# Kernel tuning notes

Hardware: AMD Instinct MI355X
Metric: run time of the kernel (lower is better)

The kernel has to match this reference:

```python
import jax, jax.numpy as jnp
from jax import lax
import numpy as np

D_MODEL = 1024
BATCH = 8
SEQ = 2048
DEPTH = 2

GRID_W = 64
CTX_LEN = 256
N_EVEN = (DEPTH + 1) // 2
N_ODD = DEPTH // 2

MLA_HEADS = 8
MLA_Q_RANK = 384
MLA_KV_RANK = 256
MLA_NOPE = 64
MLA_ROPE = 32
MLA_V = 64
MLA_QK = MLA_NOPE + MLA_ROPE
GQA_HEADS = 8
GQA_KV_HEADS = 2
GQA_DIM = 64
EVEN_SPLITS = (MLA_Q_RANK, MLA_KV_RANK, MLA_ROPE, GQA_HEADS * GQA_DIM,
               GQA_KV_HEADS * GQA_DIM, GQA_KV_HEADS * GQA_DIM)
EVEN_IN = sum(EVEN_SPLITS)
EVEN_MIX = MLA_HEADS * MLA_V + GQA_HEADS * GQA_DIM
MLSTM_HEADS = 8
MLSTM_QK = 64
MLSTM_V = 128
MLSTM_CONV = 3
MLSTM_CHUNK = 64
ODD_SPLITS = (2 * MLSTM_HEADS * MLSTM_QK, MLSTM_HEADS * MLSTM_V, MLSTM_HEADS * MLSTM_V, 4 * MLSTM_HEADS)
ODD_IN = sum(ODD_SPLITS)
D_FF = 2816
FFN_CONV = 3

Q_BLOCK = 128
ROPE_THETA = 10000.0
EPS = 1e-6


def rmsnorm(x, g):
    xf = x.astype(jnp.float32)
    y = xf * lax.rsqrt(jnp.mean(xf * xf, axis=-1, keepdims=True) + EPS)
    return (y * g.astype(jnp.float32)).astype(x.dtype)


def modulate(h, shift, scale):
    return h * (1 + scale) + shift


def split_cols(p, sizes):
    return jnp.split(p, np.cumsum(sizes)[:-1].tolist(), axis=-1)


def dwconv(x, w, b):
    width, T = w.shape[0], x.shape[1]
    left = (width - 1) // 2
    xp = jnp.pad(x, ((0, 0), (left, width - 1 - left), (0, 0)))
    return sum(xp[:, j:j + T] * w[j] for j in range(width)) + b


def axial_rope_tables(n_tokens, rot_dim):
    rows = n_tokens // GRID_W
    row = jnp.repeat(jnp.arange(rows), GRID_W).astype(jnp.float32)
    col = jnp.tile(jnp.arange(GRID_W), rows).astype(jnp.float32)
    n_freq = rot_dim // 4
    inv = ROPE_THETA ** (-jnp.arange(n_freq, dtype=jnp.float32) / n_freq)
    a_r, a_c = row[:, None] * inv, col[:, None] * inv
    ang = jnp.concatenate([a_r, a_r, a_c, a_c], axis=-1)
    return jnp.cos(ang), jnp.sin(ang)


def apply_rope(x, cos, sin):
    a1, a2, b1, b2 = jnp.split(x, 4, axis=-1)
    rot = jnp.concatenate([-a2, a1, -b2, b1], axis=-1)
    shape = (1, x.shape[1]) + (1,) * (x.ndim - 3) + (x.shape[-1],)
    return x * cos.reshape(shape).astype(x.dtype) + rot * sin.reshape(shape).astype(x.dtype)


def attend(q, k, v):
    B, T, G, R, dk = q.shape
    nb = T // Q_BLOCK
    scale = dk ** -0.5
    qb = jnp.moveaxis(q.reshape(B, nb, Q_BLOCK, G, R, dk), 1, 0)

    def block(qi):
        s = jnp.einsum('bqgrd,bsgd->bgrqs', qi, k).astype(jnp.float32) * scale
        p = jax.nn.softmax(s, axis=-1).astype(v.dtype)
        return jnp.einsum('bgrqs,bsgd->bqgrd', p, v)

    out = lax.map(block, qb)
    return jnp.moveaxis(out, 0, 1).reshape(B, T, G, R, v.shape[-1])


def mla_q(cq, g_qa, w_qb, g_q, rope):
    B, T, _ = cq.shape
    q = jnp.dot(rmsnorm(cq, g_qa), w_qb).reshape(B, T, MLA_HEADS, MLA_QK)
    q = rmsnorm(q, g_q)
    if rope is not None:
        q = jnp.concatenate([q[..., :MLA_NOPE], apply_rope(q[..., MLA_NOPE:], *rope)], axis=-1)
    return q[:, :, :, None, :]


def mla_kv(ckv, k_rope, g_kva, w_kvb, g_k, rope):
    B, T, _ = ckv.shape
    kv = jnp.dot(rmsnorm(ckv, g_kva), w_kvb).reshape(B, T, MLA_HEADS, MLA_NOPE + MLA_V)
    k_nope, v = kv[..., :MLA_NOPE], kv[..., MLA_NOPE:]
    k_pe = jnp.broadcast_to(k_rope[:, :, None, :], (B, T, MLA_HEADS, MLA_ROPE))
    k = rmsnorm(jnp.concatenate([k_nope, k_pe], axis=-1), g_k)
    if rope is not None:
        k = jnp.concatenate([k[..., :MLA_NOPE], apply_rope(k[..., MLA_NOPE:], *rope)], axis=-1)
    return k, v


def gqa_q(q, g_q, rope):
    B, T, _ = q.shape
    q = rmsnorm(q.reshape(B, T, GQA_HEADS, GQA_DIM), g_q)
    if rope is not None:
        q = apply_rope(q, *rope)
    return q.reshape(B, T, GQA_KV_HEADS, GQA_HEADS // GQA_KV_HEADS, GQA_DIM)


def gqa_kv(k, v, g_k, rope):
    B, T, _ = k.shape
    k = rmsnorm(k.reshape(B, T, GQA_KV_HEADS, GQA_DIM), g_k)
    if rope is not None:
        k = apply_rope(k, *rope)
    return k, v.reshape(B, T, GQA_KV_HEADS, GQA_DIM)


def even_mixer(h_lat, h_ctx, w_in, g_qa, w_qb, g_kva, w_kvb, g_mq, g_mk, g_gq, g_gk, w_out,
               rope_mla, rope_gqa, need_ctx_out):
    cq_l, ckv_l, kr_l, gq_l, gk_l, gv_l = split_cols(jnp.dot(h_lat, w_in), EVEN_SPLITS)
    cq_c, ckv_c, kr_c, gq_c, gk_c, gv_c = split_cols(jnp.dot(h_ctx, w_in), EVEN_SPLITS)
    ka_c, va_c = mla_kv(ckv_c, kr_c, g_kva, w_kvb, g_mk, None)
    ka_l, va_l = mla_kv(ckv_l, kr_l, g_kva, w_kvb, g_mk, rope_mla)
    kb_c, vb_c = gqa_kv(gk_c, gv_c, g_gk, None)
    kb_l, vb_l = gqa_kv(gk_l, gv_l, g_gk, rope_gqa)
    ka, va = jnp.concatenate([ka_c, ka_l], axis=1), jnp.concatenate([va_c, va_l], axis=1)
    kb, vb = jnp.concatenate([kb_c, kb_l], axis=1), jnp.concatenate([vb_c, vb_l], axis=1)

    def merge(o_a, o_b):
        B, T = o_a.shape[:2]
        return jnp.dot(jnp.concatenate([o_a.reshape(B, T, -1), o_b.reshape(B, T, -1)], axis=-1), w_out)

    out_lat = merge(attend(mla_q(cq_l, g_qa, w_qb, g_mq, rope_mla), ka, va),
                    attend(gqa_q(gq_l, g_gq, rope_gqa), kb, vb))
    out_ctx = None
    if need_ctx_out:
        out_ctx = merge(attend(mla_q(cq_c, g_qa, w_qb, g_mq, None), ka_c, va_c),
                        attend(gqa_q(gq_c, g_gq, None), kb_c, vb_c))
    return out_lat, out_ctx


def mlstm_inputs(h, w_in, conv_w, conv_b, gate_b):
    B, T, _ = h.shape
    qk, v, o, g = split_cols(jnp.dot(h, w_in), ODD_SPLITS)
    q, k = jnp.split(jax.nn.silu(dwconv(qk, conv_w, conv_b)), 2, axis=-1)

    def heads(t, d):
        return jnp.swapaxes(t.reshape(B, T, MLSTM_HEADS, d), 1, 2).astype(jnp.float32)

    g = (g + gate_b).astype(jnp.float32).reshape(B, T, 4, MLSTM_HEADS)
    g = jnp.transpose(g, (2, 0, 3, 1))
    gates = (g[0], jax.nn.log_sigmoid(g[1]), g[2], jax.nn.log_sigmoid(g[3]))
    return heads(q, MLSTM_QK), heads(k, MLSTM_QK) * MLSTM_QK ** -0.5, heads(v, MLSTM_V), o, gates


def mlstm_state_update(state, k, v, log_i, b):
    C, n, m = state
    b_last = b[..., -1]
    a = b_last[..., None] - b + log_i
    m_new = jnp.maximum(b_last + m, jnp.max(a, axis=-1))
    decay = jnp.exp(b_last + m - m_new)
    w = jnp.exp(a - m_new[..., None])
    C_new = decay[..., None, None] * C + jnp.einsum('bhs,bhsv,bhsd->bhvd', w, v, k)
    n_new = decay[..., None] * n + jnp.einsum('bhs,bhsd->bhd', w, k)
    return (C_new, n_new, m_new)


def mlstm_chunkwise(q, k, v, log_i, log_f, state0):
    B, H, T, dk = q.shape
    dv = v.shape[-1]
    L = MLSTM_CHUNK
    nc = T // L
    lower = jnp.tril(jnp.ones((L, L), dtype=bool))

    def chunks(t):
        return jnp.moveaxis(t.reshape((B, H, nc, L) + t.shape[3:]), 2, 0)

    def step(state, inp):
        C, n, m = state
        qc, kc, vc, ic, fc = inp
        b = jnp.cumsum(fc, axis=-1)
        logw = jnp.where(lower, b[..., :, None] - b[..., None, :] + ic[..., None, :], -jnp.inf)
        log_inter = b + m[..., None]
        m_t = jnp.maximum(log_inter, jnp.max(logw, axis=-1))
        w_inter = jnp.exp(log_inter - m_t)
        s = jnp.einsum('bhtd,bhsd->bhts', qc, kc) * jnp.exp(logw - m_t[..., None])
        num = w_inter[..., None] * jnp.einsum('bhvd,bhtd->bhtv', C, qc) + jnp.einsum('bhts,bhsv->bhtv', s, vc)
        den = w_inter * jnp.einsum('bhd,bhtd->bht', n, qc) + jnp.sum(s, axis=-1)
        h = num / jnp.maximum(jnp.abs(den), jnp.exp(-m_t))[..., None]
        return mlstm_state_update(state, kc, vc, ic, b), h

    state, h = lax.scan(step, state0, (chunks(q), chunks(k), chunks(v), chunks(log_i), chunks(log_f)))
    return jnp.moveaxis(h, 0, 2).reshape(B, H, T, dv), state


def mlstm_direction(q_l, k_l, v_l, li_l, lf_l, q_c, k_c, v_c, li_c, lf_c, need_ctx_out):
    B, H = q_l.shape[:2]
    state0 = (jnp.zeros((B, H, MLSTM_V, MLSTM_QK), jnp.float32),
              jnp.zeros((B, H, MLSTM_QK), jnp.float32),
              jnp.zeros((B, H), jnp.float32))
    if need_ctx_out:
        h_c, state_c = mlstm_chunkwise(q_c, k_c, v_c, li_c, lf_c, state0)
    else:
        h_c = None
        state_c = mlstm_state_update(state0, k_c, v_c, li_c, jnp.cumsum(lf_c, axis=-1))
    h_l, _ = mlstm_chunkwise(q_l, k_l, v_l, li_l, lf_l, state_c)
    return h_l, h_c


def odd_mixer(h_lat, h_ctx, w_in, conv_w, conv_b, gate_b, out_g, w_out, need_ctx_out):
    q_l, k_l, v_l, o_l, g_l = mlstm_inputs(h_lat, w_in, conv_w, conv_b, gate_b)
    q_c, k_c, v_c, o_c, g_c = mlstm_inputs(h_ctx, w_in, conv_w, conv_b, gate_b)

    def rev(t):
        return jnp.flip(t, axis=2)

    hf_l, hf_c = mlstm_direction(q_l, k_l, v_l, g_l[0], g_l[1], q_c, k_c, v_c, g_c[0], g_c[1], need_ctx_out)
    hb_l, hb_c = mlstm_direction(rev(q_l), rev(k_l), rev(v_l), rev(g_l[2]), rev(g_l[3]),
                                 rev(q_c), rev(k_c), rev(v_c), rev(g_c[2]), rev(g_c[3]), need_ctx_out)

    def readout(hf, hb, o):
        h = jnp.swapaxes(hf + rev(hb), 1, 2)
        B, T = h.shape[:2]
        h = rmsnorm(h, out_g).reshape(B, T, -1).astype(o.dtype)
        return jnp.dot(h * jax.nn.sigmoid(o), w_out)

    out_lat = readout(hf_l, hb_l, o_l)
    out_ctx = readout(hf_c, hb_c, o_c) if need_ctx_out else None
    return out_lat, out_ctx


def conv_ffn(h, w_up, conv_w, conv_b, w_down):
    gate, val = jnp.split(jnp.dot(h, w_up), 2, axis=-1)
    return jnp.dot(jax.nn.silu(dwconv(gate, conv_w, conv_b)) * val, w_down)


def setup_inputs(seed: int = 0) -> dict:
    key = jax.random.key(seed)
    keys = jax.random.split(key, 40)
    counter = iter(range(40))
    D = D_MODEL

    def nrm(shape, scale):
        return jax.random.normal(keys[next(counter)], shape, jnp.float32) * scale

    def gain(shape):
        return 1.0 + nrm(shape, 0.05)
# ... rest of the reference not shown
```

## Files before the change

### kernel.hip

```cpp
#include <hip/hip_runtime.h>
#include <hip/hip_cooperative_groups.h>
#include <cstdio>
namespace cg = cooperative_groups;

typedef unsigned short bf16_t;
using bf16x8 = __attribute__((ext_vector_type(8))) short;
using f32x16 = __attribute__((ext_vector_type(16))) float;
using f32x4 = __attribute__((ext_vector_type(4))) float;
#define DI __device__ __forceinline__
#define MFMA(a, b, c) __builtin_amdgcn_mfma_f32_32x32x16_bf16((a), (b), (c), 0, 0, 0)
#define MFMA16(a, b, c) __builtin_amdgcn_mfma_f32_16x16x32_bf16((a), (b), (c), 0, 0, 0)
#define LDS_BARRIER() do { asm volatile("s_waitcnt lgkmcnt(0)" ::: "memory"); __builtin_amdgcn_s_barrier(); asm volatile("" ::: "memory"); } while (0)
#define TID ((int)(threadIdx.x & 255))
#define HBI ((int)(threadIdx.x >> 8))

constexpr float EPSF = 1e-6f;
constexpr float LOG2E = 1.4426950408889634f;
constexpr int NTHREADS = 512;
constexpr int HB_SMEM = 73728;
constexpr int SMEM_ALL = 2 * HB_SMEM;
constexpr int GP = 72;
constexpr int CP = 132;
constexpr int ROWSS_OFF = 67584;

// ... 285 lines not shown
    __syncthreads();
#pragma unroll
    for (int j = 0; j < 8; ++j) {
        const int c = tid + 256 * j, n = c >> 4, kc = c & 15;
        const unsigned* s32 = (const unsigned*)(T + n * 130 + kc * 8);
        uint4 o; o.x = s32[0]; o.y = s32[1]; o.z = s32[2]; o.w = s32[3];
        *(uint4*)(dst + (size_t)(tn * 128 + n) * K + k0 + kc * 8) = o;
    }
    __syncthreads();
}

DI void mod_item(const Params& p, int item, char* smem) {
    const int tid = TID, lane = tid & 63, w = tid >> 6, hl = lane >> 5, cl = lane & 31;
    const int l = item / 192, n0 = (item % 192) * 32;
    float* sl = (float*)smem;
    for (int i = tid; i < 9216; i += 256) {
        int rr = i >> 10, k = i & 1023;
        float cv = rr < 8 ? p.c[rr * 1024 + k] : p.c_ctx[k];
        sl[i] = cv / (1.f + expf(-cv));
    }
    __syncthreads();
    float acc[9];
#pragma unroll
    for (int q = 0; q < 9; ++q) acc[q] = 0.f;
    const float* wp = p.ada_w + (size_t)l * 1024 * 6144 + n0 + cl;
#pragma unroll 16
    for (int kk = 0; kk < 128; ++kk) {
        const int k = w * 256 + 2 * kk + hl;
        float wv = wp[(size_t)k * 6144];
#pragma unroll
        for (int q = 0; q < 9; ++q) acc[q] += sl[q * 1024 + k] * wv;
    }
    float* red = (float*)(smem + 36864);
#pragma unroll
    for (int q = 0; q < 9; ++q) red[((w * 2 + hl) * 9 + q) * 32 + cl] = acc[q];
    __syncthreads();
    float* MOD = (float*)(p.ws + OFF_MOD);
    for (int i = tid; i < 288; i += 256) {
        int q = i >> 5, ln = i & 31;
        float sacc = 0.f;
#pragma unroll
        for (int u = 0; u < 8; ++u) sacc += red[(u * 9 + q) * 32 + ln];
        sacc += p.ada_b[l * 6144 + n0 + ln];
        MOD[(size_t)(l * 9 + q) * 6144 + n0 + ln] = sacc;
    }
    __syncthreads();
}

DI void sincos_d(double x, float& s, float& c) {
    const double TWO_PI = 6.283185307179586476925;
    double t = x / TWO_PI;
    t -= rint(t);
    double y = t * TWO_PI, y2 = y * y;
    double sv = y, cv = 1.0, ts = y, tc = 1.0;
#pragma unroll 1
    for (int k = 1; k <= 14; ++k) {
        tc *= -y2 / (double)((2 * k - 1) * (2 * k));
        ts *= -y2 / (double)((2 * k) * (2 * k + 1));
        cv += tc; sv += ts;
    }
    s = (float)sv; c = (float)cv;
}

DI void rope_tables(const Params& p) {
    float* TG = (float*)(p.ws + OFF_TABG);
    float* TM = (float*)(p.ws + OFF_TABM);
    for (int i = TID; i < 1024; i += 256) {
        int v = i >> 4, f = i & 15;
        float inv = exp2f(-(float)f / 16.f * 13.287712379549449f);
        float ang = (float)v * inv, s, c;
        sincos_d((double)ang, s, c);
        TG[i] = c; TG[1024 + i] = s;
    }
    for (int i = TID; i < 512; i += 256) {
        int v = i >> 3, f = i & 7;
        float inv = exp2f(-(float)f / 8.f * 13.287712379549449f);
        float ang = (float)v * inv, s, c;
        sincos_d((double)ang, s, c);
        TM[i] = c; TM[512 + i] = s;
    }
}

constexpr int NW = 10;
constexpr int N_WT = 8 * 12 + 3 * 8 + 2 * 8 + 8 * 8 + 8 * 44 + 22 * 8 + 8 * 44 + 22 * 8 + 8 * 26 + 8 * 8;
constexpr int N_MOD = 384;
constexpr int N_P0 = N_MOD + N_WT;
static_assert(N_P0 % 2 == 0 && N_MOD % 2 == 0, "phase 0 items are dealt to half-block pairs");

DI void phase0(const Params& p, char* smem_all) {
    char* smem = smem_all + HBI * HB_SMEM;
    if (blockIdx.x == gridDim.x - 1) {
        if (HBI == 0) rope_tables(p);
        else { for (int i = TID; i < 512; i += 256) ((uint4*)(p.ws + OFF_ZROW))[i] = make_uint4(0, 0, 0, 0); }
    }
    for (int it0 = blockIdx.x * 2; it0 < N_P0; it0 += gridDim.x * 2) {
        const int item = it0 + HBI;
        if (item < N_MOD) { mod_item(p, item, smem); continue; }
        int t = item - N_MOD;
        int wi = 0;
        int cnt[NW] = {8 * 12, 3 * 8, 2 * 8, 8 * 8, 8 * 44, 22 * 8, 8 * 44, 22 * 8, 8 * 26, 8 * 8};
#pragma unroll
        for (int i = 0; i < NW - 1; ++i) { if (wi == i && t >= cnt[i]) { t -= cnt[i]; wi = i + 1; } }
        const float* src; const float* g = nullptr; bf16_t* dst; int K, Nsrc, ntn, mode;
        switch (wi) {
            case 0: src = p.att_w_in; dst = (bf16_t*)(p.ws + OFF_WT_IN0); K = 1024; Nsrc = 1440; ntn = 12; mode = 1; break;
            case 1: src = p.mla_w_qb; g = p.mla_qa_g; dst = (bf16_t*)(p.ws + OFF_WT_QB); K = 384; Nsrc = 768; ntn = 8; mode = 2; break;
            case 2: src = p.mla_w_kvb; g = p.mla_kva_g; dst = (bf16_t*)(p.ws + OFF_WT_KVB); K = 256; Nsrc = 1024; ntn = 8; mode = 0; break;
            case 3: src = p.att_w_out; dst = (bf16_t*)(p.ws + OFF_WT_OUT0); K = 1024; Nsrc = 1024; ntn = 8; mode = 0; break;
            case 4: src = p.ffn_w_up; dst = (bf16_t*)(p.ws + OFF_WT_UP0); K = 1024; Nsrc = 5632; ntn = 44; mode = 3; break;
            case 5: src = p.ffn_w_down; dst = (bf16_t*)(p.ws + OFF_WT_DOWN0); K = 2816; Nsrc = 1024; ntn = 8; mode = 0; break;
            case 6: src = p.ffn_w_up + 1024ull * 5632; dst = (bf16_t*)(p.ws + OFF_WT_UP1); K = 1024; Nsrc = 5632; ntn = 44; mode = 3; break;
            case 7: src = p.ffn_w_down + 2816ull * 1024; dst = (bf16_t*)(p.ws + OFF_WT_DOWN1); K = 2816; Nsrc = 1024; ntn = 8; mode = 0; break;
            case 8: src = p.ml_w_in; dst = (bf16_t*)(p.ws + OFF_WT_IN1); K = 1024; Nsrc = 3104; ntn = 26; mode = 0; break;
            default: src = p.ml_w_out; dst = (bf16_t*)(p.ws + OFF_WT_OUT1); K = 1024; Nsrc = 1024; ntn = 8; mode = 0; break;
        }
        const int tn = t % ntn, tk = t / ntn;
        wtile(src, Nsrc, g, dst, K, tk * 128, tn, mode, smem);
    }
}

DI void norm_row_ptrs(int row, const float* srcLat, const float* srcCtx, const float* mod, int shift_idx, const float*& src, const float*& sh) {
    int mb;
    if (row < 16384) { src = srcLat + (size_t)row * 1024; mb = row >> 11; }
    else { src = srcCtx + (size_t)(row - 16384) * 1024; mb = 8; }
    sh = mod + (size_t)mb * 6144 + shift_idx * 1024;
}
DI void norm_row_finish(const float4 (&v)[4], float ss, const float* g, const float* sh, bf16_t* dst, int lane) {
#pragma unroll
    for (int o = 32; o >= 1; o >>= 1) ss += __shfl_xor(ss, o);
    const float rstd = rsqrtf(ss * (1.f / 1024.f) + EPSF);
    const float* sc = sh + 1024;
#pragma unroll
    for (int j = 0; j < 4; ++j) {
        const int c = j * 256 + lane * 4;
        const float4 gv = *(const float4*)(g + c), shv = *(const float4*)(sh + c), scv = *(const float4*)(sc + c);
        const float o0 = v[j].x * rstd * gv.x * (1.f + scv.x) + shv.x;
        const float o1 = v[j].y * rstd * gv.y * (1.f + scv.y) + shv.y;
        const float o2 = v[j].z * rstd * gv.z * (1.f + scv.z) + shv.z;
        const float o3 = v[j].w * rstd * gv.w * (1.f + scv.w) + shv.w;
        uint2 o; o.x = pack2(o0, o1); o.y = pack2(o2, o3);
        *(uint2*)(dst + c) = o;
    }
}
DI void phase_norm(const Params& p, const float* srcLat, const float* srcCtx, const float* g, const float* mod, int shift_idx, int nrows) {
    const int lane = threadIdx.x & 63, w = threadIdx.x >> 6;
    bf16_t* H = (bf16_t*)(p.ws + OFF_H);
    for (int row = (blockIdx.x * 8 + w) * 2; row < nrows; row += gridDim.x * 16) {
        const float *srcA, *shA, *srcB, *shB;
        norm_row_ptrs(row, srcLat, srcCtx, mod, shift_idx, srcA, shA);
        norm_row_ptrs(row + 1, srcLat, srcCtx, mod, shift_idx, srcB, shB);
        float4 va[4], vb[4];
        float sa = 0.f, sb = 0.f;
#pragma unroll
        for (int j = 0; j < 4; ++j) { va[j] = *(const float4*)(srcA + j * 256 + lane * 4); vb[j] = *(const float4*)(srcB + j * 256 + lane * 4); }
#pragma unroll
        for (int j = 0; j < 4; ++j) { sa += va[j].x * va[j].x + va[j].y * va[j].y + va[j].z * va[j].z + va[j].w * va[j].w; sb += vb[j].x * vb[j].x + vb[j].y * vb[j].y + vb[j].z * vb[j].z + vb[j].w * vb[j].w; }
        norm_row_finish(va, sa, g, shA, H + (size_t)row * 1024, lane);
        norm_row_finish(vb, sb, g, shB, H + (size_t)(row + 1) * 1024, lane);
    }
}

template <int Q>
DI void rope_apply(float* v, const float* tab, int rw, int cl) {
#pragma unroll
    for (int f = 0; f < Q; ++f) {
        float cr = tab[rw * Q + f], sr = tab[64 * Q + rw * Q + f], cc = tab[cl * Q + f], sc = tab[64 * Q + cl * Q + f];
        float a1 = v[f], a2 = v[Q + f], b1 = v[2 * Q + f], b2 = v[3 * Q + f];
        v[f] = a1 * cr - a2 * sr; v[Q + f] = a2 * cr + a1 * sr;
        v[2 * Q + f] = b1 * cc - b2 * sc; v[3 * Q + f] = b2 * cc + b1 * sc;
    }
}

DI void phase_inproj0(const Params& p, char* smem_all) {
    const bf16_t* H = (const bf16_t*)(p.ws + OFF_H);
    const bf16_t* W = (const bf16_t*)(p.ws + OFF_WT_IN0);
    const float* TG = (const float*)(p.ws + OFF_TABG);
    for (int id = blockIdx.x; id < 72 * 6; id += gridDim.x) {
        const int nt2 = id / 72, mt2 = id % 72;
        auto epi = [&](const float* Cs, int si, int sj, int tid) {
            const int nt = 2 * nt2 + sj, m0 = (2 * mt2 + si) * 128;
            int b, t0; bool lat; row_info(m0, b, t0, lat);
            const int s0 = lat ? 256 + t0 : t0;
            if (nt < 5) {
                const int row = tid & 127, half = tid >> 7;
                const float4* cp = (const float4*)(Cs + row * CP + half * 64);
                float ss = 0.f;
#pragma unroll
                for (int i = 0; i < 16; ++i) { float4 f = cp[i]; ss += f.x * f.x + f.y * f.y + f.z * f.z + f.w * f.w; }
                const float rstd = rsqrtf(ss * (1.f / 64.f) + EPSF);
                const float* g = nt < 4 ? p.gqa_q_g : p.gqa_k_g;
                const float osc = nt < 4 ? 0.125f * LOG2E : 1.f;
                bf16_t* dst;
                if (nt < 4) dst = (bf16_t*)(p.ws + OFF_QG) + ((size_t)(b * 2304 + s0 + row) * 8 + nt * 2 + half) * 64;
                else dst = (bf16_t*)(p.ws + OFF_KG) + ((size_t)(b * 2304 + s0 + row) * 2 + half) * 64;
                const int t = t0 + row;
#pragma unroll 1
                for (int hh = 0; hh < 2; ++hh) {
                    float v[32];
#pragma unroll
                    for (int i = 0; i < 8; ++i) { float4 f = cp[hh * 8 + i]; const float4 gv = *(const float4*)(g + hh * 32 + 4 * i);
                        v[4 * i] = f.x * rstd * gv.x; v[4 * i + 1] = f.y * rstd * gv.y; v[4 * i + 2] = f.z * rstd * gv.z; v[4 * i + 3] = f.w * rstd * gv.w; }
// ... 224 lines not shown
#pragma unroll
            for (int i = 0; i < 16; ++i) { mx = fmaxf(mx, s[0][i]); mx = fmaxf(mx, s[1][i]); }
            mx = fmaxf(mx, __shfl_xor(mx, 32));
            if (__any(mx > 8.f)) {
                const float d = fmaxf(mx, 0.f);
                const float alpha = __builtin_amdgcn_exp2f(-d);
                l *= alpha;
#pragma unroll
                for (int i = 0; i < 16; ++i) { o[0][i] *= alpha; o[1][i] *= alpha; s[0][i] -= d; s[1][i] -= d; }
                m += d;
            }
            float ps = 0.f;
#pragma unroll
            for (int kk = 0; kk < 2; ++kk)
#pragma unroll
                for (int i = 0; i < 16; ++i) { float pv = __builtin_amdgcn_exp2f(s[kk][i]); s[kk][i] = pv; ps += pv; }
            l += ps;
#pragma unroll
            for (int kk = 0; kk < 2; ++kk)
#pragma unroll
                for (int s2 = 0; s2 < 2; ++s2) {
                    const bf16x8 pb = pack_frag(s[kk][8 * s2 + 0], s[kk][8 * s2 + 1], s[kk][8 * s2 + 2], s[kk][8 * s2 + 3], s[kk][8 * s2 + 4], s[kk][8 * s2 + 5], s[kk][8 * s2 + 6], s[kk][8 * s2 + 7]);
#pragma unroll
                    for (int dt = 0; dt < 2; ++dt) {
                        const bf16_t* vp = Vs + (dt * 32 + r) * VP + kk * 32 + 16 * s2 + 4 * h;
                        uint2 lo = *(const uint2*)vp, hi = *(const uint2*)(vp + 8);
                        uint4 vu; vu.x = lo.x; vu.y = lo.y; vu.z = hi.x; vu.w = hi.y;
                        o[dt] = MFMA(__builtin_bit_cast(bf16x8, vu), pb, o[dt]);
                    }
                }
        }
        if (kt + 2 < nkt) ASWRITE(b, 0)
        if (kt + 4 < nkt) AGLOAD(b, (kt + 4) * 64)
        LDS_BARRIER();
    }
#undef AGLOAD
#undef ASWRITE
    l += __shfl_xor(l, 32);
    const float inv = 1.f / l;
    bf16_t* Os = (bf16_t*)smem_os + (size_t)w * 32 * 72;
#pragma unroll
    for (int dt = 0; dt < 2; ++dt)
#pragma unroll
        for (int g = 0; g < 4; ++g) {
            uint2 u; u.x = pack2(o[dt][4 * g] * inv, o[dt][4 * g + 1] * inv); u.y = pack2(o[dt][4 * g + 2] * inv, o[dt][4 * g + 3] * inv);
            *(uint2*)(Os + r * 72 + dt * 32 + 8 * g + 4 * h) = u;
        }
    __syncthreads();
#pragma unroll
    for (int j = 0; j < 4; ++j) {
        int c = lane + 64 * j, row = c >> 3, cc = c & 7;
        uint4 u = *(const uint4*)(Os + row * 72 + cc * 8);
        *(uint4*)(Odst + (size_t)(w * 32 + row) * 1024 + cc * 8) = u;
    }
    __syncthreads();
}

DI void phase_attn(const Params& p, char* smem_all) {
    char* smem = smem_all;
    char* smem_os = smem_all + 65536 + HBI * 20480;
    bf16_t* O = (bf16_t*)(p.ws + OFF_H);
    for (int it0 = blockIdx.x * 2; it0 < 2304; it0 += gridDim.x * 2) {
        const int item = it0 + HBI;
        int b, kind, hq, qb, nkeys, sq0, orow;
        if (item < 2048) { qb = item & 15; hq = (item >> 4) & 7; kind = (item >> 7) & 1; b = item >> 8; sq0 = 256 + qb * 128; nkeys = 2304; orow = b * 2048 + qb * 128; }
        else { int it = item - 2048; qb = it & 1; hq = (it >> 1) & 7; kind = (it >> 4) & 1; b = it >> 5; sq0 = qb * 128; nkeys = 256; orow = 16384 + b * 256 + qb * 128; }
        bf16_t* od = O + (size_t)orow * 1024 + kind * 512 + hq * 64;
        if (kind == 0) {
            const bf16_t* Q = (const bf16_t*)(p.ws + OFF_QM) + ((size_t)(b * 2304 + sq0) * 8 + hq) * 96;
            const bf16_t* K = (const bf16_t*)(p.ws + OFF_KM) + ((size_t)(b * 2304) * 8 + hq) * 96;
            const bf16_t* VT = (const bf16_t*)(p.ws + OFF_VMT) + (size_t)(b * 8 + hq) * 64 * 2304;
            attn_body<96>(Q, 768, K, 768, VT, nkeys, od, smem, smem_os);
        } else {
            const int kvh = hq >> 2;
            const bf16_t* Q = (const bf16_t*)(p.ws + OFF_QG) + ((size_t)(b * 2304 + sq0) * 8 + hq) * 64;
            const bf16_t* K = (const bf16_t*)(p.ws + OFF_KG) + ((size_t)(b * 2304) * 2 + kvh) * 64;
            const bf16_t* VT = (const bf16_t*)(p.ws + OFF_VGT) + (size_t)(b * 2 + kvh) * 64 * 2304;
            attn_body<64>(Q, 512, K, 128, VT, nkeys, od, smem, smem_os);
        }
    }
}

DI void phase_proj_resid(const Params& p, const bf16_t* A, int K, const bf16_t* W, const float* mod, int gate_idx,
                         const float* srcLat, const float* srcCtx, float* dstLat, float* dstCtx, int mtiles2, bool ctx_small, char* smem_all) {
    for (int id = blockIdx.x; id < mtiles2 * 4; id += gridDim.x) {
        const int nt2 = id / mtiles2, mt2 = id % mtiles2;
        auto epi = [&](const float* Cs, int si, int sj, int tid) {
            const int nt = 2 * nt2 + sj, m0 = (2 * mt2 + si) * 128;
            const float* src; float* dst; int mb;
            if (m0 < 16384) { src = srcLat + (size_t)m0 * 1024; dst = dstLat + (size_t)m0 * 1024; mb = m0 >> 11; }
            else { src = srcCtx + (size_t)(m0 - 16384) * 1024; dst = dstCtx + (size_t)(m0 - 16384) * 1024; mb = 8; }
            epi_resid(Cs, src + nt * 128, dst + nt * 128, mod + (size_t)mb * 6144 + gate_idx * 1024 + nt * 128, tid);
        };
        const int r0 = g_row(0), r1 = g_row(1), r2 = g_row(2), r3 = g_row(3);
        const bf16_t* Ab = A + (size_t)mt2 * 256 * K;
        const bf16_t* Bb = W + (size_t)nt2 * 256 * K;
        gemm256(p.ws, Ab + (size_t)r0 * K + g_chunk(r0) * 8, Ab + (size_t)r1 * K + g_chunk(r1) * 8, Ab + (size_t)r2 * K + g_chunk(r2) * 8, Ab + (size_t)r3 * K + g_chunk(r3) * 8,
                Bb + (size_t)b_perm(r0) * K + g_chunk(r0) * 8, Bb + (size_t)b_perm(r1) * K + g_chunk(r1) * 8, Bb + (size_t)b_perm(r2) * K + g_chunk(r2) * 8, Bb + (size_t)b_perm(r3) * K + g_chunk(r3) * 8,
                K, smem_all, epi);
    }
    if (ctx_small) {
        for (int hq = blockIdx.x; hq < 64; hq += gridDim.x) {
            const int mt2 = 64 + (hq >> 3), nt = hq & 7;
            auto epi = [&](const float* Cs, int si, int, int tid) {
                const int m0 = (2 * mt2 + si) * 128 - 16384;
                epi_resid(Cs, srcCtx + (size_t)m0 * 1024 + nt * 128, dstCtx + (size_t)m0 * 1024 + nt * 128, mod + (size_t)8 * 6144 + gate_idx * 1024 + nt * 128, tid);
            };
            const int r0 = g_row(0), r1 = g_row(1), r2 = g_row(2), r3 = g_row(3);
            const bf16_t* Ab = A + (size_t)mt2 * 256 * K;
            const bf16_t* Bb = W + (size_t)nt * 128 * K;
            gemm256<0>(p.ws, Ab + (size_t)r0 * K + g_chunk(r0) * 8, Ab + (size_t)r1 * K + g_chunk(r1) * 8, Ab + (size_t)r2 * K + g_chunk(r2) * 8, Ab + (size_t)r3 * K + g_chunk(r3) * 8,
                       Bb + (size_t)b_perm(r0) * K + g_chunk(r0) * 8, Bb + (size_t)b_perm(r1) * K + g_chunk(r1) * 8, Bb + (size_t)b_perm(r2) * K + g_chunk(r2) * 8, Bb + (size_t)b_perm(r3) * K + g_chunk(r3) * 8,
                       K, smem_all, epi);
        }
    }
}

DI float4 conv4(float4 w0, float4 w1, float4 w2, float4 bb, float4 gm, float4 g0, float4 gp, float4 v) {
    float4 o;
    o.x = siluf_(w0.x * gm.x + w1.x * g0.x + w2.x * gp.x + bb.x) * v.x;
    o.y = siluf_(w0.y * gm.y + w1.y * g0.y + w2.y * gp.y + bb.y) * v.y;
    o.z = siluf_(w0.z * gm.z + w1.z * g0.z + w2.z * gp.z + bb.z) * v.z;
    o.w = siluf_(w0.w * gm.w + w1.w * g0.w + w2.w * gp.w + bb.w) * v.w;
    return o;
}
DI void halo_info(int mt, int& base, int& T, int& tstart) {
    int ti;
    if (mt < 136) { base = (mt / 17) * 2048; T = 2048; ti = mt % 17; }
    else { int q = mt - 136; base = 16384 + (q / 3) * 256; T = 256; ti = q % 3; }
    tstart = 126 * ti - 1;
}
DI const bf16_t* halo_ptr(const bf16_t* H, const bf16_t* Z, int mt2, int row) {
    int base, T, tstart; halo_info(2 * mt2 + (row >> 7), base, T, tstart);
    const int t = tstart + (row & 127);
    return (t >= 0 && t < T) ? H + (size_t)(base + t) * 1024 + g_chunk(row) * 8 : Z;
}
DI void phase_ffn_up(const Params& p, const bf16_t* W, const float* convw, const float* convb, int mtiles2, char* smem_all) {
    const bf16_t* H = (const bf16_t*)(p.ws + OFF_H);
    const bf16_t* Z = (const bf16_t*)(p.ws + OFF_ZROW);
    bf16_t* ACT = (bf16_t*)(p.ws + OFF_ACT);
    for (int id = blockIdx.x; id < mtiles2 * 22; id += gridDim.x) {
        const int nt2 = id / mtiles2, mt2 = id % mtiles2;
        auto epi = [&](const float* Cs, int si, int sj, int tid) {
            const int nt = 2 * nt2 + sj;
            int base, T, tstart; halo_info(2 * mt2 + si, base, T, tstart);
            const int cc = tid & 7;
            const int cg0 = nt * 64 + cc * 8;
            const float4 w0a = *(const float4*)(convw + cg0), w0b = *(const float4*)(convw + cg0 + 4);
            const float4 w1a = *(const float4*)(convw + 2816 + cg0), w1b = *(const float4*)(convw + 2816 + cg0 + 4);
            const float4 w2a = *(const float4*)(convw + 5632 + cg0), w2b = *(const float4*)(convw + 5632 + cg0 + 4);
            const float4 bba = *(const float4*)(convb + cg0), bbb = *(const float4*)(convb + cg0 + 4);
#pragma unroll
            for (int j = 0; j < 4; ++j) {
                const int rr = (tid >> 3) + 32 * j, t = tstart + rr;
                if (rr >= 1 && rr <= 126 && t < T) {
                    const float4* a = (const float4*)(Cs + (rr - 1) * CP + cc * 8);
                    const float4* bq = (const float4*)(Cs + rr * CP + cc * 8);
                    const float4* c = (const float4*)(Cs + (rr + 1) * CP + cc * 8);
                    const float4* d = (const float4*)(Cs + rr * CP + 64 + cc * 8);
                    const float4 oa = conv4(w0a, w1a, w2a, bba, a[0], bq[0], c[0], d[0]);
                    const float4 ob = conv4(w0b, w1b, w2b, bbb, a[1], bq[1], c[1], d[1]);
                    uint4 u; u.x = pack2(oa.x, oa.y); u.y = pack2(oa.z, oa.w); u.z = pack2(ob.x, ob.y); u.w = pack2(ob.z, ob.w);
                    *(uint4*)(ACT + (size_t)(base + t) * 2816 + cg0) = u;
                }
            }
        };
        const int r0 = g_row(0), r1 = g_row(1), r2 = g_row(2), r3 = g_row(3);
        const bf16_t* Bb = W + (size_t)nt2 * 256 * 1024;
        gemm256(p.ws, halo_ptr(H, Z, mt2, r0), halo_ptr(H, Z, mt2, r1), halo_ptr(H, Z, mt2, r2), halo_ptr(H, Z, mt2, r3),
                Bb + (size_t)b_perm(r0) * 1024 + g_chunk(r0) * 8, Bb + (size_t)b_perm(r1) * 1024 + g_chunk(r1) * 8, Bb + (size_t)b_perm(r2) * 1024 + g_chunk(r2) * 8, Bb + (size_t)b_perm(r3) * 1024 + g_chunk(r3) * 8,
                1024, smem_all, epi);
    }
}

DI void inproj1_epi(const Params& p, const float* Cs, int nt, int m0, int tid) {
    if (nt < 8) epi_store_bf16(Cs, (bf16_t*)(p.ws + OFF_QKRAW) + (size_t)m0 * 1024 + nt * 128, 1024, tid);
    else if (nt < 16) epi_store_bf16(Cs, (bf16_t*)(p.ws + OFF_V1) + (size_t)m0 * 1024 + (nt - 8) * 128, 1024, tid);
    else if (nt < 24) epi_store_bf16(Cs, (bf16_t*)(p.ws + OFF_OG) + (size_t)m0 * 1024 + (nt - 16) * 128, 1024, tid);
    else if (nt == 24) {
        const int row = tid >> 1, half = tid & 1;
        float* dst = (float*)(p.ws + OFF_GATES) + (size_t)(m0 + row) * 32 + half * 16;
#pragma unroll 4
        for (int i = 0; i < 16; ++i) {
            int c = half * 16 + i;
            float v = Cs[row * CP + c] + p.ml_gate_b[c];
            if (c & 8) v = logsigmoidf_(v);
            dst[i] = v;
        }
    }
}
DI void inproj1_tile_of(int f, int& nt2, int& mt2) { if (f < 576) { nt2 = f / 72; mt2 = f % 72; } else { const int g = f - 576; nt2 = 8 + g / 64; mt2 = g % 64; } }
DI void phase_inproj1(const Params& p, char* smem_all) {
    const bf16_t* H = (const bf16_t*)(p.ws + OFF_H);
    const bf16_t* W = (const bf16_t*)(p.ws + OFF_WT_IN1);
    const int G = gridDim.x, nfr = 832 / G, rem = 832 - nfr * G, nhalf = 2 * rem + 72;
    const int r0 = g_row(0), r1 = g_row(1), r2 = g_row(2), r3 = g_row(3);
#define IN1_ARGS p.ws, Ab + (size_t)r0 * 1024 + g_chunk(r0) * 8, Ab + (size_t)r1 * 1024 + g_chunk(r1) * 8, Ab + (size_t)r2 * 1024 + g_chunk(r2) * 8, Ab + (size_t)r3 * 1024 + g_chunk(r3) * 8, \
                Bb + (size_t)b_perm(r0) * 1024 + g_chunk(r0) * 8, Bb + (size_t)b_perm(r1) * 1024 + g_chunk(r1) * 8, Bb + (size_t)b_perm(r2) * 1024 + g_chunk(r2) * 8, Bb + (size_t)b_perm(r3) * 1024 + g_chunk(r3) * 8, \
// ... 297 lines not shown
__device__ __forceinline__ unsigned xb_ld(unsigned* p)              { return __hip_atomic_load(p, __ATOMIC_RELAXED, __HIP_MEMORY_SCOPE_AGENT); }
__device__ __forceinline__ unsigned xb_add(unsigned* p, unsigned v) { return __hip_atomic_fetch_add(p, v, __ATOMIC_RELAXED, __HIP_MEMORY_SCOPE_AGENT); }
__device__ __forceinline__ unsigned xb_xcc_id() { return (unsigned)__builtin_amdgcn_s_getreg((3 << 11) | 20) & 0xFu; }
#define XB_SPIN(cond, bar) do { unsigned _sp = 0; while (cond) { __builtin_amdgcn_s_sleep(1); \
    if ((++_sp & 255u) == 0u) { if (xb_ld(&(bar)[XB_TMO])) break; if (_sp > XB_SPIN_CAP) { atomicAdd(&(bar)[XB_TMO], 1u); break; } } } } while (0)

struct XcdBarrier {
    unsigned* bar; unsigned x;
    volatile LAS unsigned* st;
};

__device__ __forceinline__ XcdBarrier xcd_barrier_post(unsigned* bar, volatile LAS unsigned* st) {
    XcdBarrier b; b.bar = bar; b.x = xb_xcc_id(); b.st = st;
    if (threadIdx.x == 0) (void)xb_add(&bar[XB_XCNT(b.x)], 1u);
    return b;
}
__device__ __forceinline__ void xcd_barrier_complete(unsigned* bar, unsigned x, unsigned& nloc, unsigned& nx) {
    const unsigned G = gridDim.x * gridDim.y * gridDim.z;
    unsigned sum, cnt, mine, sp = 0u;
    for (;;) {
        sum = 0u; cnt = 0u; mine = 0u;
#pragma unroll
        for (unsigned j = 0; j < 16; ++j) { const unsigned c = xb_ld(&bar[XB_XCNT(j)]); sum += c; cnt += (c > 0u) ? 1u : 0u; mine = (j == x) ? c : mine; }
        if (sum == G) break;
        __builtin_amdgcn_s_sleep(1);
        if ((++sp & 255u) == 0u) { if (xb_ld(&bar[XB_TMO])) break; if (sp > XB_SPIN_CAP) { atomicAdd(&bar[XB_TMO], 1u); break; } }
    }
    nloc = mine > 0u ? mine : 1u; nx = cnt > 0u ? cnt : 1u;
}

__device__ __forceinline__ void xcd_barrier(const XcdBarrier& b) {
    asm volatile("s_waitcnt vmcnt(0)" ::: "memory");
    __syncthreads();
    if (threadIdx.x == 0) {
        unsigned* bar = b.bar;
        __builtin_amdgcn_s_waitcnt(0);
        unsigned nloc = b.st[0], nx = b.st[1];
        if (nloc == 0u) { xcd_barrier_complete(bar, b.x, nloc, nx); b.st[0] = nloc; b.st[1] = nx; }
        const unsigned old = xb_add(&bar[XB_XSUB(b.x)], 1u);
        const unsigned gen = old / nloc;
        if (old + 1u == (gen + 1u) * nloc) {
            __builtin_amdgcn_fence(__ATOMIC_RELEASE, "agent");
            asm volatile("s_waitcnt vmcnt(0)" ::: "memory");
            const unsigned og = xb_add(&bar[XB_TOP], 1u);
            const unsigned tg = og / nx;
            if (og + 1u == (tg + 1u) * nx) xb_add(&bar[XB_TOPGEN], 1u);
            else XB_SPIN(xb_ld(&bar[XB_TOPGEN]) == tg, bar);
            __builtin_amdgcn_fence(__ATOMIC_ACQUIRE, "agent");
            xb_add(&bar[XB_XGEN(b.x)], 1u);
            asm volatile("s_waitcnt vmcnt(0)" ::: "memory");
        } else {
            XB_SPIN(xb_ld(&bar[XB_XGEN(b.x)]) == gen, bar);
            __builtin_amdgcn_fence(__ATOMIC_ACQUIRE, "agent");
            asm volatile("s_waitcnt vmcnt(0)" ::: "memory");
        }
    }
    __syncthreads();
}


__global__ void __launch_bounds__(NTHREADS, 2) __attribute__((amdgpu_waves_per_eu(2, 2))) fwd_megakernel(Params p) {
    __shared__ __attribute__((aligned(1024))) char smem[SMEM_ALL];
    cg::grid_group grid = cg::this_grid();
    __shared__ uint4 xb_words;
    if (threadIdx.x == 0) xb_words = make_uint4(0u, 0u, 0u, 0u);
    __syncthreads();
    XcdBarrier xb = xcd_barrier_post((unsigned*)(p.ws + OFF_BAR), (volatile LAS unsigned*)&xb_words);
    const float* MOD0 = (const float*)(p.ws + OFF_MOD);
    const float* MOD1 = MOD0 + 9 * 6144;
    float* XRC = (float*)(p.ws + OFF_XRC);
    const bf16_t* Hb = (const bf16_t*)(p.ws + OFF_H);

    phase0(p, smem);
    if (p.ws == nullptr) grid.sync();
    xcd_barrier(xb);
    phase_norm(p, p.x, p.ctx, p.norm1_g, MOD0, 0, 18432);
    xcd_barrier(xb);
    phase_inproj0(p, smem);
    xcd_barrier(xb);
    phase_mla_up(p, smem);
    xcd_barrier(xb);
    phase_attn(p, smem);
    xcd_barrier(xb);
    phase_proj_resid(p, Hb, 1024, (const bf16_t*)(p.ws + OFF_WT_OUT0), MOD0, 2, p.x, p.ctx, p.out, XRC, 64, true, smem);
    xcd_barrier(xb);
    phase_norm(p, p.out, XRC, p.norm2_g, MOD0, 3, 18432);
    xcd_barrier(xb);
    phase_ffn_up(p, (const bf16_t*)(p.ws + OFF_WT_UP0), p.ffn_conv_w, p.ffn_conv_b, 80, smem);
    xcd_barrier(xb);
    phase_proj_resid(p, (const bf16_t*)(p.ws + OFF_ACT), 2816, (const bf16_t*)(p.ws + OFF_WT_DOWN0), MOD0, 5, p.out, XRC, p.out, XRC, 64, true, smem);
    xcd_barrier(xb);
    phase_norm(p, p.out, XRC, p.norm1_g + 1024, MOD1, 0, 18432);
    xcd_barrier(xb);
    phase_inproj1(p, smem);
    xcd_barrier(xb);
    phase_qkconv(p);
    xcd_barrier(xb);
    phase_mlstm(p, smem);
    xcd_barrier(xb);
    phase_mix(p);
    xcd_barrier(xb);
    phase_proj_resid(p, Hb, 1024, (const bf16_t*)(p.ws + OFF_WT_OUT1), MOD1, 2, p.out, XRC, p.out, XRC, 64, false, smem);
    xcd_barrier(xb);
    phase_norm(p, p.out, XRC, p.norm2_g + 1024, MOD1, 3, 16384);
    xcd_barrier(xb);
    phase_ffn_up(p, (const bf16_t*)(p.ws + OFF_WT_UP1), p.ffn_conv_w + 3 * 2816, p.ffn_conv_b + 2816, 68, smem);
    xcd_barrier(xb);
    phase_proj_resid(p, (const bf16_t*)(p.ws + OFF_ACT), 2816, (const bf16_t*)(p.ws + OFF_WT_DOWN1), MOD1, 5, p.out, XRC, p.out, XRC, 64, false, smem);
}

extern "C" void kernel_launch(void* const* d_in, const int* in_sizes, int n_in, void* d_out, int out_size, void* d_ws, size_t ws_size,
                              hipStream_t stream) {
    static int grid_blocks = 0;
    if (!grid_blocks) {
        int dev = 0, cus = 0, per_cu = 0;
        hipGetDevice(&dev);
        hipDeviceGetAttribute(&cus, hipDeviceAttributeMultiprocessorCount, dev);
        hipOccupancyMaxActiveBlocksPerMultiprocessor(&per_cu, fwd_megakernel, NTHREADS, 0);
        if (per_cu < 1) per_cu = 1;
        if (per_cu > 1) per_cu = 1;
        grid_blocks = cus * per_cu;
        if (ws_size < WS_END) fprintf(stderr, "kernel_launch: workspace too small: %zu < %zu\n", ws_size, (size_t)WS_END);
    }
    Params p{};
    const float** pf = (const float**)&p;
    for (int i = 0; i < 28; ++i) pf[i] = (const float*)d_in[i];
    p.out = (float*)d_out;
    p.ws = (char*)d_ws;
    hipMemsetAsync((char*)d_ws + OFF_BAR, 0, 16384, stream);
    void* args[] = {&p};
    hipError_t e = hipLaunchCooperativeKernel((void*)fwd_megakernel, dim3(grid_blocks), dim3(NTHREADS), args, 0, stream);
    if (e != hipSuccess) fprintf(stderr, "cooperative launch failed: %s (grid %d)\n", hipGetErrorString(e), grid_blocks);
}
```

Baseline: 1.789 ms.

## Defer layer-1 weight conversion into idle blocks of layer-0 down projection

Phase 0 now converts only the weights used by layer 0. The layer-1 weight transposes/casts (FFN up/down, mLSTM in/out) are moved to the end of the layer-0 FFN down-projection phase. That phase has only 256 tiles, so blocks past the first 64 have spare time there and do the conversion, overlapping it with the GEMM instead of stretching phase 0. Because the layer-1 weights are only read after the next barriers, ordering is preserved, but load balance now depends on the grid size (the 64-block split is hardcoded).

Measured after the change: 1.759 ms. No clear change (-1.7%).

```diff
diff --git a/kernel.hip b/kernel.hip
--- a/kernel.hip
+++ b/kernel.hip
@@ -391,10 +391,33 @@
 }
 
 constexpr int NW = 10;
-constexpr int N_WT = 8 * 12 + 3 * 8 + 2 * 8 + 8 * 8 + 8 * 44 + 22 * 8 + 8 * 44 + 22 * 8 + 8 * 26 + 8 * 8;
+constexpr int N_WT0 = 8 * 12 + 3 * 8 + 2 * 8 + 8 * 8 + 8 * 44 + 22 * 8;
+constexpr int N_WT1 = 8 * 44 + 22 * 8 + 8 * 26 + 8 * 8;
 constexpr int N_MOD = 384;
-constexpr int N_P0 = N_MOD + N_WT;
-static_assert(N_P0 % 2 == 0 && N_MOD % 2 == 0, "phase 0 items are dealt to half-block pairs");
+constexpr int N_P0 = N_MOD + N_WT0;
+static_assert(N_P0 % 2 == 0 && N_MOD % 2 == 0 && N_WT1 % 2 == 0, "items are dealt to half-block pairs");
+
+DI void wtile_item(const Params& p, int t, char* smem) {
+    int wi = 0;
+    int cnt[NW] = {8 * 12, 3 * 8, 2 * 8, 8 * 8, 8 * 44, 22 * 8, 8 * 44, 22 * 8, 8 * 26, 8 * 8};
+#pragma unroll
+    for (int i = 0; i < NW - 1; ++i) { if (wi == i && t >= cnt[i]) { t -= cnt[i]; wi = i + 1; } }
+    const float* src; const float* g = nullptr; bf16_t* dst; int K, Nsrc, ntn, mode;
+    switch (wi) {
+        case 0: src = p.att_w_in; dst = (bf16_t*)(p.ws + OFF_WT_IN0); K = 1024; Nsrc = 1440; ntn = 12; mode = 1; break;
+        case 1: src = p.mla_w_qb; g = p.mla_qa_g; dst = (bf16_t*)(p.ws + OFF_WT_QB); K = 384; Nsrc = 768; ntn = 8; mode = 2; break;
+        case 2: src = p.mla_w_kvb; g = p.mla_kva_g; dst = (bf16_t*)(p.ws + OFF_WT_KVB); K = 256; Nsrc = 1024; ntn = 8; mode = 0; break;
+        case 3: src = p.att_w_out; dst = (bf16_t*)(p.ws + OFF_WT_OUT0); K = 1024; Nsrc = 1024; ntn = 8; mode = 0; break;
+        case 4: src = p.ffn_w_up; dst = (bf16_t*)(p.ws + OFF_WT_UP0); K = 1024; Nsrc = 5632; ntn = 44; mode = 3; break;
+        case 5: src = p.ffn_w_down; dst = (bf16_t*)(p.ws + OFF_WT_DOWN0); K = 2816; Nsrc = 1024; ntn = 8; mode = 0; break;
+        case 6: src = p.ffn_w_up + 1024ull * 5632; dst = (bf16_t*)(p.ws + OFF_WT_UP1); K = 1024; Nsrc = 5632; ntn = 44; mode = 3; break;
+        case 7: src = p.ffn_w_down + 2816ull * 1024; dst = (bf16_t*)(p.ws + OFF_WT_DOWN1); K = 2816; Nsrc = 1024; ntn = 8; mode = 0; break;
+        case 8: src = p.ml_w_in; dst = (bf16_t*)(p.ws + OFF_WT_IN1); K = 1024; Nsrc = 3104; ntn = 26; mode = 0; break;
+        default: src = p.ml_w_out; dst = (bf16_t*)(p.ws + OFF_WT_OUT1); K = 1024; Nsrc = 1024; ntn = 8; mode = 0; break;
+    }
+    const int tn = t % ntn, tk = t / ntn;
+    wtile(src, Nsrc, g, dst, K, tk * 128, tn, mode, smem);
+}
 
 DI void phase0(const Params& p, char* smem_all) {
     char* smem = smem_all + HBI * HB_SMEM;
@@ -404,28 +427,15 @@
     }
     for (int it0 = blockIdx.x * 2; it0 < N_P0; it0 += gridDim.x * 2) {
         const int item = it0 + HBI;
-        if (item < N_MOD) { mod_item(p, item, smem); continue; }
-        int t = item - N_MOD;
-        int wi = 0;
-        int cnt[NW] = {8 * 12, 3 * 8, 2 * 8, 8 * 8, 8 * 44, 22 * 8, 8 * 44, 22 * 8, 8 * 26, 8 * 8};
-#pragma unroll
-        for (int i = 0; i < NW - 1; ++i) { if (wi == i && t >= cnt[i]) { t -= cnt[i]; wi = i + 1; } }
-        const float* src; const float* g = nullptr; bf16_t* dst; int K, Nsrc, ntn, mode;
-        switch (wi) {
-            case 0: src = p.att_w_in; dst = (bf16_t*)(p.ws + OFF_WT_IN0); K = 1024; Nsrc = 1440; ntn = 12; mode = 1; break;
-            case 1: src = p.mla_w_qb; g = p.mla_qa_g; dst = (bf16_t*)(p.ws + OFF_WT_QB); K = 384; Nsrc = 768; ntn = 8; mode = 2; break;
-            case 2: src = p.mla_w_kvb; g = p.mla_kva_g; dst = (bf16_t*)(p.ws + OFF_WT_KVB); K = 256; Nsrc = 1024; ntn = 8; mode = 0; break;
-            case 3: src = p.att_w_out; dst = (bf16_t*)(p.ws + OFF_WT_OUT0); K = 1024; Nsrc = 1024; ntn = 8; mode = 0; break;
-            case 4: src = p.ffn_w_up; dst = (bf16_t*)(p.ws + OFF_WT_UP0); K = 1024; Nsrc = 5632; ntn = 44; mode = 3; break;
-            case 5: src = p.ffn_w_down; dst = (bf16_t*)(p.ws + OFF_WT_DOWN0); K = 2816; Nsrc = 1024; ntn = 8; mode = 0; break;
-            case 6: src = p.ffn_w_up + 1024ull * 5632; dst = (bf16_t*)(p.ws + OFF_WT_UP1); K = 1024; Nsrc = 5632; ntn = 44; mode = 3; break;
-            case 7: src = p.ffn_w_down + 2816ull * 1024; dst = (bf16_t*)(p.ws + OFF_WT_DOWN1); K = 2816; Nsrc = 1024; ntn = 8; mode = 0; break;
-            case 8: src = p.ml_w_in; dst = (bf16_t*)(p.ws + OFF_WT_IN1); K = 1024; Nsrc = 3104; ntn = 26; mode = 0; break;
-            default: src = p.ml_w_out; dst = (bf16_t*)(p.ws + OFF_WT_OUT1); K = 1024; Nsrc = 1024; ntn = 8; mode = 0; break;
-        }
-        const int tn = t % ntn, tk = t / ntn;
-        wtile(src, Nsrc, g, dst, K, tk * 128, tn, mode, smem);
-    }
+        if (item < N_MOD) mod_item(p, item, smem);
+        else wtile_item(p, item - N_MOD, smem);
+    }
+}
+DI void convert_l1_weights(const Params& p, char* smem_all) {
+    char* smem = smem_all + HBI * HB_SMEM;
+    const int G = gridDim.x, first = G > 64 ? 64 : 0, nfree = G - first;
+    if ((int)blockIdx.x < first) return;
+    for (int it0 = ((int)blockIdx.x - first) * 2; it0 < N_WT1; it0 += nfree * 2) wtile_item(p, N_WT0 + it0 + HBI, smem);
 }
 
 DI void norm_row_ptrs(int row, const float* srcLat, const float* srcCtx, const float* mod, int shift_idx, const float*& src, const float*& sh) {
@@ -816,7 +826,7 @@
 }
 
 DI void phase_proj_resid(const Params& p, const bf16_t* A, int K, const bf16_t* W, const float* mod, int gate_idx,
-                         const float* srcLat, const float* srcCtx, float* dstLat, float* dstCtx, int mtiles2, bool ctx_small, char* smem_all) {
+                         const float* srcLat, const float* srcCtx, float* dstLat, float* dstCtx, int mtiles2, bool ctx_small, bool conv_l1, char* smem_all) {
     for (int id = blockIdx.x; id < mtiles2 * 4; id += gridDim.x) {
         const int nt2 = id / mtiles2, mt2 = id % mtiles2;
         auto epi = [&](const float* Cs, int si, int sj, int tid) {
@@ -848,6 +858,7 @@
                        K, smem_all, epi);
         }
     }
+    if (conv_l1) convert_l1_weights(p, smem_all);
 }
 
 DI float4 conv4(float4 w0, float4 w1, float4 w2, float4 bb, float4 gm, float4 g0, float4 gp, float4 v) {
@@ -1311,13 +1322,13 @@
     xcd_barrier(xb);
     phase_attn(p, smem);
     xcd_barrier(xb);
-    phase_proj_resid(p, Hb, 1024, (const bf16_t*)(p.ws + OFF_WT_OUT0), MOD0, 2, p.x, p.ctx, p.out, XRC, 64, true, smem);
+    phase_proj_resid(p, Hb, 1024, (const bf16_t*)(p.ws + OFF_WT_OUT0), MOD0, 2, p.x, p.ctx, p.out, XRC, 64, true, false, smem);
     xcd_barrier(xb);
     phase_norm(p, p.out, XRC, p.norm2_g, MOD0, 3, 18432);
     xcd_barrier(xb);
     phase_ffn_up(p, (const bf16_t*)(p.ws + OFF_WT_UP0), p.ffn_conv_w, p.ffn_conv_b, 80, smem);
     xcd_barrier(xb);
-    phase_proj_resid(p, (const bf16_t*)(p.ws + OFF_ACT), 2816, (const bf16_t*)(p.ws + OFF_WT_DOWN0), MOD0, 5, p.out, XRC, p.out, XRC, 64, true, smem);
+    phase_proj_resid(p, (const bf16_t*)(p.ws + OFF_ACT), 2816, (const bf16_t*)(p.ws + OFF_WT_DOWN0), MOD0, 5, p.out, XRC, p.out, XRC, 64, true, true, smem);
     xcd_barrier(xb);
     phase_norm(p, p.out, XRC, p.norm1_g + 1024, MOD1, 0, 18432);
     xcd_barrier(xb);
@@ -1329,13 +1340,13 @@
     xcd_barrier(xb);
     phase_mix(p);
     xcd_barrier(xb);
-    phase_proj_resid(p, Hb, 1024, (const bf16_t*)(p.ws + OFF_WT_OUT1), MOD1, 2, p.out, XRC, p.out, XRC, 64, false, smem);
+    phase_proj_resid(p, Hb, 1024, (const bf16_t*)(p.ws + OFF_WT_OUT1), MOD1, 2, p.out, XRC, p.out, XRC, 64, false, false, smem);
     xcd_barrier(xb);
     phase_norm(p, p.out, XRC, p.norm2_g + 1024, MOD1, 3, 16384);
     xcd_barrier(xb);
     phase_ffn_up(p, (const bf16_t*)(p.ws + OFF_WT_UP1), p.ffn_conv_w + 3 * 2816, p.ffn_conv_b + 2816, 68, smem);
     xcd_barrier(xb);
-    phase_proj_resid(p, (const bf16_t*)(p.ws + OFF_ACT), 2816, (const bf16_t*)(p.ws + OFF_WT_DOWN1), MOD1, 5, p.out, XRC, p.out, XRC, 64, false, smem);
+    phase_proj_resid(p, (const bf16_t*)(p.ws + OFF_ACT), 2816, (const bf16_t*)(p.ws + OFF_WT_DOWN1), MOD1, 5, p.out, XRC, p.out, XRC, 64, false, false, smem);
 }
 
 extern "C" void kernel_launch(void* const* d_in, const int* in_sizes, int n_in, void* d_out, int out_size, void* d_ws, size_t ws_size,
```
